# Kernel optimization log

Hardware: AMD Instinct MI355X
Metric: run time of the kernel (lower is better)

The kernel has to match this reference:

```python
"""Two-layer interleaved hybrid decoder trunk (causal).

Layer i uses token mixer (i mod 2): even layers use dilated sliding-window
attention (LongNet-style mixture of dilations) with a shared T5 relative-position
bias, odd layers use an S5-style complex-diagonal state-space layer. Each mixer
branch is Mamba-style gated: its input projection also produces a SiLU gate of
the branch width that multiplies the branch output before the output projection.
Sandwich RMSNorm: x <- x + RMSNorm_post(mixer(RMSNorm_pre(x))).

Inputs:  x (BATCH, SEQ, D_MODEL) float32 plus parameters (see setup_inputs).
Output:  (BATCH, SEQ, D_MODEL).
"""
import math
import jax, jax.numpy as jnp
from jax import lax

D_MODEL = 1024
BATCH = 8
SEQ = 2048
DEPTH = 2

N_MIXERS = 2
HEAD_DIM = 64
ATTN_HEADS = D_MODEL // HEAD_DIM
ATTN_WIDTH = ATTN_HEADS * HEAD_DIM
DILATED_GROUPS = ((128, 1), (512, 4), (2048, 16))
N_GROUPS_A = len(DILATED_GROUPS)
ATTN_IN_COLS = 3 * N_GROUPS_A * ATTN_WIDTH + ATTN_WIDTH
REL_BUCKETS = 32
REL_MAX_DIST = 2048
SSM_WIDTH = D_MODEL
SSM_GROUP = 16
SSM_N_GROUPS = SSM_WIDTH // SSM_GROUP
SSM_STATE = 64
N_ATTN_LAYERS = (DEPTH + 1) // 2
N_SSM_LAYERS = DEPTH // 2
EPS = 1e-6
NEG = -1e30


def rms_norm(x, g):
    xf = x.astype(jnp.float32)
    y = xf * lax.rsqrt(jnp.mean(xf * xf, axis=-1, keepdims=True) + EPS) * g.astype(jnp.float32)
    return y.astype(x.dtype)


def t5_bucket(dist):
    """Causal T5 bucketing of non-negative int32 distances into REL_BUCKETS buckets."""
    max_exact = REL_BUCKETS // 2
    n = jnp.maximum(dist, 1).astype(jnp.float32)
    large = max_exact + (jnp.log(n / max_exact) / math.log(REL_MAX_DIST / max_exact)
                         * (REL_BUCKETS - max_exact)).astype(jnp.int32)
    large = jnp.minimum(large, REL_BUCKETS - 1)
    return jnp.where(dist < max_exact, dist, large)


def dilated_group_attention(q, k, v, rel_bias, window, dilation):
    """Causal dilated sliding window: query t attends to t - j*dilation, j = 0..window/dilation.
    q,k,v: (B, S, H, E). Returns output (B, S, H, E) and log-sum-exp (B, S, H)."""
    B, S, H, E = q.shape
    steps = window // dilation
    blk = steps
    L = S // dilation
    nb = -(-L // blk)
    Lp = nb * blk

    def to_sub(t):
        t = t.reshape(B, L, dilation, H, E)
        return jnp.pad(t, ((0, 0), (0, Lp - L), (0, 0), (0, 0), (0, 0)))

    qs = to_sub(q).reshape(B, nb, blk, dilation, H, E)
    front = ((0, 0), (blk, 0), (0, 0), (0, 0), (0, 0))
    ks = jnp.pad(to_sub(k), front).reshape(B, nb + 1, blk, dilation, H, E)
    vs = jnp.pad(to_sub(v), front).reshape(B, nb + 1, blk, dilation, H, E)
    kw = jnp.concatenate([ks[:, :-1], ks[:, 1:]], axis=2)
    vw = jnp.concatenate([vs[:, :-1], vs[:, 1:]], axis=2)

    i = jnp.arange(blk)[:, None]
    j = jnp.arange(2 * blk)[None, :]
    back = blk + i - j
    band = (back >= 0) & (back <= steps)
    valid = band[None] & ((jnp.arange(nb)[:, None, None] > 0) | (j[None] >= blk))
    bias = rel_bias[t5_bucket(jnp.maximum(back, 0) * dilation)]
    bias = jnp.transpose(bias, (2, 0, 1)).astype(jnp.float32)

    scale = HEAD_DIM ** -0.5
    logits = jnp.einsum('bnqrhe,bnkrhe->bnrhqk', qs, kw,
                        preferred_element_type=jnp.float32) * scale + bias
    logits = jnp.where(valid[None, :, None, None], logits, NEG)
    lse = jax.nn.logsumexp(logits, axis=-1)
    p = jnp.exp(logits - lse[..., None])
    o = jnp.einsum('bnrhqk,bnkrhe->bnqrhe', p.astype(v.dtype), vw)
    o = o.reshape(B, Lp, dilation, H, E)[:, :L].reshape(B, S, H, E)
    lse = jnp.transpose(lse, (0, 1, 4, 2, 3)).reshape(B, Lp, dilation, H)[:, :L].reshape(B, S, H)
    return o, lse


def dilated_attention_mixer(h, w_in, w_out, rel_bias):
    B, S, _ = h.shape
    proj = h @ w_in
    n_qkv = 3 * N_GROUPS_A * ATTN_WIDTH
    qkv = proj[..., :n_qkv].reshape(B, S, 3, N_GROUPS_A, ATTN_HEADS, HEAD_DIM)
    z = proj[..., n_qkv:]
    outs, lses = [], []
    for g, (window, dilation) in enumerate(DILATED_GROUPS):
        o, l = dilated_group_attention(qkv[:, :, 0, g], qkv[:, :, 1, g], qkv[:, :, 2, g],
                                       rel_bias, window, dilation)
        outs.append(o)
        lses.append(l)
    wts = jax.nn.softmax(jnp.stack(lses), axis=0)
    o = jnp.sum(wts[..., None] * jnp.stack(outs).astype(jnp.float32), axis=0)
    o = o.reshape(B, S, ATTN_WIDTH).astype(h.dtype)
    return (o * jax.nn.silu(z)) @ w_out


def s5_scan(u, a_re, a_im, log_dt, b_re, b_im, c_re, c_im, d_skip):
    """Grouped MIMO complex-diagonal SSM, ZOH discretised. u: (B, S, SSM_WIDTH)."""
    B, S, _ = u.shape
    f = jnp.float32
    uf = u.astype(f).reshape(B, S, SSM_N_GROUPS, SSM_GROUP)
    A = lax.complex(a_re.astype(f), a_im.astype(f))
    dt = jnp.exp(log_dt.astype(f))[:, None]
    a_bar = jnp.exp(A * dt)
    Bm = lax.complex(b_re.astype(f), b_im.astype(f))
    b_bar = ((a_bar - 1.0) / A)[..., None] * Bm
    bu = jnp.einsum('bsgc,gpc->bsgp', uf.astype(jnp.complex64), b_bar)
    a_elems = jnp.broadcast_to(a_bar, bu.shape)

    def combine(left, right):
        return (right[0] * left[0], right[0] * left[1] + right[1])

    _, states = lax.associative_scan(combine, (a_elems, bu), axis=1)
    Cm = lax.complex(c_re.astype(f), c_im.astype(f))
    y = jnp.einsum('bsgp,gcp->bsgc', states, Cm).real
    y = y + d_skip.astype(f).reshape(SSM_N_GROUPS, SSM_GROUP) * uf
    return y.reshape(B, S, SSM_WIDTH).astype(u.dtype)


def s5_mixer(h, w_in, a_re, a_im, log_dt, b_re, b_im, c_re, c_im, d_skip, w_glu, b_glu, w_out):
    proj = h @ w_in
    u, z = proj[..., :SSM_WIDTH], proj[..., SSM_WIDTH:]
    y = s5_scan(u, a_re, a_im, log_dt, b_re, b_im, c_re, c_im, d_skip)
    g = jax.nn.gelu(y)
    y = g * jax.nn.sigmoid(g @ w_glu + b_glu)
    return (y * jax.nn.silu(z)) @ w_out


def setup_inputs(seed: int = 0) -> dict:
    key = jax.random.key(seed)
    ks = jax.random.split(key, 24)
    nrm = jax.random.normal
    f = jnp.float32
    NA, NS, D = N_ATTN_LAYERS, N_SSM_LAYERS, D_MODEL
    G, P, C, E = SSM_N_GROUPS, SSM_STATE, SSM_GROUP, SSM_WIDTH
    x = nrm(ks[0], (BATCH, SEQ, D), f)
    rel_bias = 0.5 * nrm(ks[1], (REL_BUCKETS, ATTN_HEADS), f)
    attn_pre_norm = 1.0 + 0.05 * nrm(ks[2], (NA, D), f)
    attn_w_in = nrm(ks[3], (NA, D, ATTN_IN_COLS), f) * D ** -0.5
    attn_w_out = nrm(ks[4], (NA, ATTN_WIDTH, D), f) * ATTN_WIDTH ** -0.5
    attn_post_norm = 1.0 + 0.05 * nrm(ks[5], (NA, D), f)
    ssm_pre_norm = 1.0 + 0.05 * nrm(ks[6], (NS, D), f)
    ssm_w_in = nrm(ks[7], (NS, D, 2 * E), f) * D ** -0.5
    ssm_a_re = -0.5 + 0.01 * nrm(ks[8], (NS, G, P), f)
    ssm_a_im = math.pi * jnp.arange(P, dtype=f)[None, None, :] + 0.01 * nrm(ks[9], (NS, G, P), f)
    ssm_log_dt = jax.random.uniform(ks[10], (NS, G), f, math.log(1e-3), math.log(1e-1))
    ssm_b_re = nrm(ks[11], (NS, G, P, C), f) * (2 * C) ** -0.5
    ssm_b_im = nrm(ks[12], (NS, G, P, C), f) * (2 * C) ** -0.5
    ssm_c_re = nrm(ks[13], (NS, G, C, P), f) * (2 * P) ** -0.5
    ssm_c_im = nrm(ks[14], (NS, G, C, P), f) * (2 * P) ** -0.5
    ssm_d = nrm(ks[15], (NS, E), f)
    ssm_w_glu = nrm(ks[16], (NS, E, E), f) * E ** -0.5
    ssm_b_glu = 0.02 * nrm(ks[17], (NS, E), f)
    ssm_w_out = nrm(ks[18], (NS, E, D), f) * E ** -0.5
    ssm_post_norm = 1.0 + 0.05 * nrm(ks[19], (NS, D), f)
    return {"x": x, "rel_bias": rel_bias,
            "attn_pre_norm": attn_pre_norm, "attn_w_in": attn_w_in,
            "attn_w_out": attn_w_out, "attn_post_norm": attn_post_norm,
            "ssm_pre_norm": ssm_pre_norm, "ssm_w_in": ssm_w_in,
            "ssm_a_re": ssm_a_re, "ssm_a_im": ssm_a_im, "ssm_log_dt": ssm_log_dt,
            "ssm_b_re": ssm_b_re, "ssm_b_im": ssm_b_im,
            "ssm_c_re": ssm_c_re, "ssm_c_im": ssm_c_im, "ssm_d": ssm_d,
            "ssm_w_glu": ssm_w_glu, "ssm_b_glu": ssm_b_glu,
            "ssm_w_out": ssm_w_out, "ssm_post_norm": ssm_post_norm}


def reference(x, rel_bias, attn_pre_norm, attn_w_in, attn_w_out, attn_post_norm,
              ssm_pre_norm, ssm_w_in, ssm_a_re, ssm_a_im, ssm_log_dt,
              ssm_b_re, ssm_b_im, ssm_c_re, ssm_c_im, ssm_d,
              ssm_w_glu, ssm_b_glu, ssm_w_out, ssm_post_norm):
    for i in range(DEPTH):
        j = i // N_MIXERS
        if i % N_MIXERS == 0:
            h = rms_norm(x, attn_pre_norm[j])
            h = dilated_attention_mixer(h, attn_w_in[j], attn_w_out[j], rel_bias)
            x = x + rms_norm(h, attn_post_norm[j])
        else:
            h = rms_norm(x, ssm_pre_norm[j])
            h = s5_mixer(h, ssm_w_in[j], ssm_a_re[j], ssm_a_im[j], ssm_log_dt[j],
                         ssm_b_re[j], ssm_b_im[j], ssm_c_re[j], ssm_c_im[j], ssm_d[j],
                         ssm_w_glu[j], ssm_b_glu[j], ssm_w_out[j])
            x = x + rms_norm(h, ssm_post_norm[j])
    return x
```

## Files before the change

kernel.hip:

```cpp
#include <hip/hip_runtime.h>
#include <cstdio>
#include <cstdint>

#ifndef MK_N_LAUNCHES
#define MK_N_LAUNCHES 1
#endif
#define OPT_GEMM_IN 1
#define OPT_GEMM_AO 1
#define OPT_GEMM_SI 1
#define OPT_GEMM_GLU 1
#define OPT_GEMM_SO 1
#define OPT_ATTN 1
#define OPT_SCAN 1

#define GAS __attribute__((address_space(1)))
#define LAS __attribute__((address_space(3)))
typedef unsigned short bf16;
typedef short bf16x8 __attribute__((ext_vector_type(8)));
typedef float f32x4 __attribute__((ext_vector_type(4)));
typedef float f32x16 __attribute__((ext_vector_type(16)));
typedef unsigned u32x4 __attribute__((ext_vector_type(4)));
typedef unsigned u32x2 __attribute__((ext_vector_type(2)));
typedef GAS unsigned gu32;

constexpr int BATCH = 8, SEQ = 2048, D = 1024, M = BATCH * SEQ;
constexpr int NIN = 10240;
constexpr int HM = M / 2;
constexpr int NPH = 12;
constexpr int N_LAUNCHES = MK_N_LAUNCHES;
constexpr float EPS = 1e-6f;
constexpr float LOG2E = 1.4426950408889634f;
constexpr float C2 = 0.125f * LOG2E;

constexpr size_t MiB = 1u << 20;
constexpr size_t WS_CTL = 0, CTL_ZERO_BYTES = 1 * MiB;
constexpr size_t WS_WT_IN = 2 * MiB, WS_WT_AO = 22 * MiB, WS_WT_SI = 24 * MiB, WS_WT_GLU = 28 * MiB, WS_WT_SO = 30 * MiB;
constexpr size_t WS_W1 = 32 * MiB, WS_WY = 36 * MiB;
constexpr size_t WS_SMALL = 48 * MiB;
constexpr size_t WS_OG = 49 * MiB;
constexpr size_t WS_Q = 81 * MiB, WS_K = 129 * MiB, WS_VT = 177 * MiB, WS_SZ = 225 * MiB;
constexpr size_t WS_H2 = 81 * MiB;
constexpr size_t WS_XN2 = 145 * MiB, WS_UG = 177 * MiB, WS_SZ2 = 209 * MiB;
constexpr size_t WS_GB = 81 * MiB, WS_Y2 = 113 * MiB, WS_H3 = 145 * MiB;
constexpr size_t WS_END = 256 * MiB;
constexpr int SM_LAM = 0;
constexpr int SM_LAMT = SM_LAM + 64 * 64 * 2;
// ... 222 lines not shown
                const float ex = expf(xr), sh = sinf(0.5f * yi), nr = expm1f(xr) * cs - 2.f * sh * sh, ni = ex * sn, den = are * are + aim * aim;
                ff[2 * tid] = (nr * are + ni * aim) / den; ff[2 * tid + 1] = (ni * are - nr * aim) / den; }
            for (int i = tid; i < 16 * 64; i += 512) { const int c = i >> 6, p = i & 63; cc[2 * i] = P_c_re[(g * 16 + c) * 64 + p]; cc[2 * i + 1] = P_c_im[(g * 16 + c) * 64 + p]; }
            __syncthreads();
            for (int i = tid; i < 64 * 16; i += 512) { const int p = i >> 4; const float br = P_b_re[g * 1024 + i], bi = P_b_im[g * 1024 + i], fr = ff[2 * p], fi = ff[2 * p + 1];
                bb[2 * i] = fr * br - fi * bi; bb[2 * i + 1] = fr * bi + fi * br; }
            __syncthreads();
            for (int i = tid; i < 4096; i += 512) { const int l = i >> 8, co = (i >> 4) & 15, ci = i & 15; float acc = 0.f;
                for (int p = 0; p < 64; ++p) { const float cr = cc[2 * (co * 64 + p)], cim = cc[2 * (co * 64 + p) + 1], lr = lam[2 * (l * 64 + p)], li = lam[2 * (l * 64 + p) + 1], br = bb[2 * (p * 16 + ci)], bi = bb[2 * (p * 16 + ci) + 1];
                    acc += cr * (lr * br - li * bi) - cim * (lr * bi + li * br); }
                if (l == 0 && co == ci) acc += P_dskip[g * 16 + co];
                kt[i] = acc; }
            __syncthreads();
            bf16* W1 = WSB(WS_W1) + (size_t)g * 128 * 256; bf16* WY = WSB(WS_WY) + (size_t)g * 256 * 384;
            for (int rr = tid; rr < 128 * 32; rr += 512) { const int n = rr >> 5, k0 = (rr & 31) * 8, s_ = k0 >> 4, c0 = k0 & 15, p = n & 63, im = n >> 6;
                const float lr = lam[2 * ((15 - s_) * 64 + p)], li = lam[2 * ((15 - s_) * 64 + p) + 1]; float v[8];
#pragma unroll
                for (int e = 0; e < 8; ++e) { const float br = bb[2 * (p * 16 + c0 + e)], bi = bb[2 * (p * 16 + c0 + e) + 1]; v[e] = im ? (lr * bi + li * br) : (lr * br - li * bi); }
                u32x4 o; o.x = pk2(v[0], v[1]); o.y = pk2(v[2], v[3]); o.z = pk2(v[4], v[5]); o.w = pk2(v[6], v[7]); *(GAS u32x4*)(W1 + (size_t)n * 256 + k0) = o; }
            for (int rr = tid; rr < 256 * 48; rr += 512) { const int n = rr / 48, k0 = (rr % 48) * 8, tau = n >> 4, co = n & 15; float v[8];
                if (k0 < 256) { const int s_ = k0 >> 4, ci0 = k0 & 15;
#pragma unroll
                    for (int e = 0; e < 8; ++e) v[e] = (tau >= s_) ? kt[((tau - s_) * 16 + co) * 16 + ci0 + e] : 0.f;
                } else {
#pragma unroll
                    for (int e = 0; e < 8; ++e) { const int kk = k0 - 256 + e, p = kk & 63, im = kk >> 6;
                        const float cr = cc[2 * (co * 64 + p)], cim = cc[2 * (co * 64 + p) + 1], lr = lam[2 * ((tau + 1) * 64 + p)], li = lam[2 * ((tau + 1) * 64 + p) + 1];
                        v[e] = im ? -(cr * li + cim * lr) : (cr * lr - cim * li); } }
                u32x4 o; o.x = pk2(v[0], v[1]); o.y = pk2(v[2], v[3]); o.z = pk2(v[4], v[5]); o.w = pk2(v[6], v[7]); *(GAS u32x4*)(WY + (size_t)n * 384 + k0) = o; }
        }
    }
}

template <class Epi> __device__ __forceinline__ void naive_gemm(Frame& F, const bf16* A, const bf16* Bt, int Mrows, int N, int K, const Epi& epi) {
    const int ntn = N / 32, nt = (Mrows / 32) * ntn;
    const int gw = blockIdx.x * 8 + F.wave, NGW = F.G * 8;
    const int r32 = lane_id() & 31, hi = lane_id() >> 5;
    for (int tile = gw; tile < nt; tile += NGW) {
        const int tm = tile / ntn, tn = tile % ntn;
        f32x16 acc = {};
        const bf16* ap = A + (size_t)(tm * 32 + r32) * K + hi * 8;
        const bf16* bp = Bt + (size_t)(tn * 32 + r32) * K + hi * 8;
#pragma unroll 4
        for (int k = 0; k < K; k += 16) {
            const bf16x8 a = *(const GAS bf16x8*)(ap + k); const bf16x8 b = *(const GAS bf16x8*)(bp + k);
            acc = __builtin_amdgcn_mfma_f32_32x32x16_bf16(a, b, acc, 0, 0, 0);
        }
#pragma unroll
        for (int r = 0; r < 16; ++r) epi(tm * 32 + (r & 3) + 8 * (r >> 2) + 4 * hi, tn * 32 + r32, acc[r]);
    }
}
struct EnInProj {
    bf16 *Qh, *Kh, *VTh, *SZh;
    __device__ __forceinline__ void operator()(int m, int n, float v) const {
        const int bl = m >> 11, t = m & 2047;
        if (n < 9216) {
            const int tq = n / 3072, rem = n % 3072, g = rem >> 10, hh = (rem >> 6) & 15, e = rem & 63, sh = 2 * g;
            const int row = (t & ((1 << sh) - 1)) * (2048 >> sh) + (t >> sh);
            const size_t hb = (size_t)((bl * 3 + g) * 16 + hh);
            if (tq == 0) Qh[(hb * 2048 + row) * 64 + e] = (bf16)f2bf(v * C2);
            else if (tq == 1) Kh[(hb * 2048 + row) * 64 + e] = (bf16)f2bf(v);
            else VTh[(hb * 64 + e) * 2048 + row] = (bf16)f2bf(v);
        } else SZh[(size_t)m * 1024 + (n - 9216)] = (bf16)f2bf(silu_f(v));
    }
};
struct EnF32 { float* out; __device__ __forceinline__ void operator()(int m, int n, float v) const { out[(size_t)m * 1024 + n] = v; } };
struct EnSsmIn {
    bf16 *UG, *SZ2;
    __device__ __forceinline__ void operator()(int m, int n, float v) const {
        if (n < 1024) { const int g = n >> 4, c = n & 15, b = m >> 11, t = m & 2047; UG[((size_t)(b * 64 + g) * 2048 + t) * 16 + c] = (bf16)f2bf(v); }
        else SZ2[(size_t)m * 1024 + (n - 1024)] = (bf16)f2bf(silu_f(v));
    }
};
struct EnGlu {
    const bf16 *GB, *SZ2; const float* bglu; bf16* Y2;
    __device__ __forceinline__ void operator()(int m, int n, float v) const {
        const size_t o = (size_t)m * 1024 + n; const float gv = bf2f(GB[o]);
        Y2[o] = (bf16)f2bf(gv * sigmoid_f(v + bglu[n]) * bf2f(SZ2[o]));
    }
};

namespace pg8 {
constexpr int BM = 256, BK = 64, HALF = 128, HTB = HALF * BK * 2, STAGE_BYTES = 8 * HTB, NXCD = 8, WGM = 8;
__host__ __device__ __forceinline__ int lds_byte(int r, int c) { const int st = (r >> 4) * 2 + (c >> 5), rr = r & 15, cc = c & 31, ob = rr * 64 + cc * 2; return st * 1024 + (ob ^ (((ob >> 9) & 1) << 5)); }
__host__ __device__ __forceinline__ void stage_rc(int b, int& R, int& C) { const int st = b / 1024, sb = b % 1024, swz = sb ^ (((sb >> 9) & 1) << 5); R = (st >> 1) * 16 + swz / 64; C = (st & 1) * 32 + (swz % 64) / 2; }
__host__ __device__ __forceinline__ int perm32(int rho) { const int n = rho >> 4, i = rho & 15; return 8 * (i >> 2) + 4 * n + (i & 3); }
struct Unit { int pm, pn; };
struct StaticOrder {
    int nM, nN, nwg, G, c;
    __host__ __device__ void init(int M_, int N_, int G_, int c_) { nM = M_ / BM; nN = N_ / BM; nwg = nM * nN; G = G_; c = c_; }
    __host__ __device__ bool next(int i, Unit& u) const {
        const long L = (long)i * G + c; if (L >= nwg) return false;
        int wgid = (int)L; { const int q = nwg / NXCD, r = nwg % NXCD, xcd = wgid % NXCD, off = wgid / NXCD; wgid = (xcd < r ? xcd * (q + 1) : r * (q + 1) + (xcd - r) * q) + off; }
        const int nig = WGM * nN, gid = wgid / nig, fm = gid * WGM, gsz = (nM - fm) < WGM ? (nM - fm) : WGM;
        u.pm = fm + ((wgid % nig) % gsz); u.pn = (wgid % nig) / gsz; return true;
// ... 19 lines not shown
    __device__ __forceinline__ int brow(int kind, int cl) const { return kind == 0 ? cl : (kind == 1 ? 4 * (cl & 31) + (cl >> 5) : 16 * (cl & 7) + (cl >> 3)); }
};

struct EpiF32 {
    static constexpr bool PERM = false;
    float* C; int ldc;
    __device__ __forceinline__ void operator()(const f32x4 (&acc)[2][2][4][2], const Unit& u, int wr, int wc, int fr, int fq) const {
        const int row0 = u.pm * BM + wr * 64 + fr, col0 = u.pn * BM + wc * 32 + 4 * fq;
#pragma unroll
        for (int ai = 0; ai < 2; ++ai)
#pragma unroll
            for (int m = 0; m < 4; ++m) { float* rowp = C + (size_t)(row0 + ai * HALF + m * 16) * ldc + col0;
#pragma unroll
                for (int bj = 0; bj < 2; ++bj)
#pragma unroll
                    for (int n = 0; n < 2; ++n) *(f32x4*)(rowp + bj * HALF + n * 16) = acc[ai][bj][m][n]; }
    }
};
struct EpiInProj {
    static constexpr bool PERM = true;
    bf16 *Qh, *Kh, *VTh, *SZh;
    __device__ __forceinline__ void operator()(const f32x4 (&acc)[2][2][4][2], const Unit& u, int wr, int wc, int fr, int fq) const {
        if (u.pn < 24) {
            const int tq = u.pn >= 12 ? 1 : 0, pnn = u.pn - 12 * tq, g = pnn >> 2, sh = 2 * g, hq = (pnn & 3) * 4;
            const float sc = tq ? 1.f : C2; bf16* base = tq ? Kh : Qh;
#pragma unroll
            for (int ai = 0; ai < 2; ++ai)
#pragma unroll
                for (int m = 0; m < 4; ++m) {
                    const int rowl = u.pm * BM + ai * HALF + wr * 64 + m * 16 + fr, bl = rowl >> 11, t = rowl & 2047;
                    const int row = (t & ((1 << sh) - 1)) * (2048 >> sh) + (t >> sh);
#pragma unroll
                    for (int bj = 0; bj < 2; ++bj) { const int c8 = bj * HALF + wc * 32 + 8 * fq, hh = hq + (c8 >> 6), e0 = c8 & 63;
                        bf16* dst = base + ((size_t)((bl * 3 + g) * 16 + hh) * 2048 + row) * 64 + e0;
                        *(u32x4*)dst = pack8(acc[ai][bj][m][0] * sc, acc[ai][bj][m][1] * sc); } }
        } else if (u.pn < 36) {
            const int pv = u.pn - 24, g = pv >> 2, hq = (pv & 3) * 4, bl = u.pm >> 3, t0 = (u.pm & 7) * 256;
#pragma unroll
            for (int ai = 0; ai < 2; ++ai)
#pragma unroll
                for (int m = 0; m < 4; ++m) {
                    const int r = ai * HALF + wr * 64 + m * 16 + fr, hh = hq + (r >> 6), e = r & 63;
                    bf16* rowp = VTh + ((size_t)((bl * 3 + g) * 16 + hh) * 64 + e) * 2048;
#pragma unroll
                    for (int bj = 0; bj < 2; ++bj) { const int th = t0 + HALF * bj;
                        const int pos = g == 0 ? th + 32 * wc + 8 * fq : (g == 1 ? wc * 512 + (th >> 2) + 8 * fq : (4 * wc + fq) * 128 + (th >> 4));
                        *(u32x4*)(rowp + pos) = pack8(acc[ai][bj][m][0], acc[ai][bj][m][1]); } }
        } else {
#pragma unroll
            for (int ai = 0; ai < 2; ++ai)
#pragma unroll
                for (int m = 0; m < 4; ++m) {
                    const int rowl = u.pm * BM + ai * HALF + wr * 64 + m * 16 + fr;
#pragma unroll
                    for (int bj = 0; bj < 2; ++bj) { const int col = (u.pn - 36) * BM + bj * HALF + wc * 32 + 8 * fq;
                        f32x4 v0 = acc[ai][bj][m][0], v1 = acc[ai][bj][m][1];
#pragma unroll
                        for (int j = 0; j < 4; ++j) { v0[j] = silu_f(v0[j]); v1[j] = silu_f(v1[j]); }
                        *(u32x4*)(SZh + (size_t)rowl * 1024 + col) = pack8(v0, v1); } }
        }
    }
};
struct EpiSsmIn {
    static constexpr bool PERM = true;
    bf16 *UG, *SZ2;
    __device__ __forceinline__ void operator()(const f32x4 (&acc)[2][2][4][2], const Unit& u, int wr, int wc, int fr, int fq) const {
#pragma unroll
        for (int ai = 0; ai < 2; ++ai)
#pragma unroll
            for (int m = 0; m < 4; ++m) {
                const int row = u.pm * BM + ai * HALF + wr * 64 + m * 16 + fr, b = row >> 11, t = row & 2047;
#pragma unroll
                for (int bj = 0; bj < 2; ++bj) { const int col = u.pn * BM + bj * HALF + wc * 32 + 8 * fq;
                    f32x4 v0 = acc[ai][bj][m][0], v1 = acc[ai][bj][m][1];
                    if (u.pn < 4) { const int g = col >> 4, c0 = col & 15; *(u32x4*)(UG + ((size_t)(b * 64 + g) * 2048 + t) * 16 + c0) = pack8(v0, v1); }
                    else {
#pragma unroll
                        for (int j = 0; j < 4; ++j) { v0[j] = silu_f(v0[j]); v1[j] = silu_f(v1[j]); }
                        *(u32x4*)(SZ2 + (size_t)row * 1024 + (col - 1024)) = pack8(v0, v1); } } }
    }
// ... 97 lines not shown
                for (int m = 0; m < 4; ++m)
#pragma unroll
                    for (int n = 0; n < 2; ++n) acc[a][b][m][n] = (f32x4){0.f, 0.f, 0.f, 0.f};
        cur = nxt; cA = nA; cB = nB; ckind = nkind; ++ui;
        if constexpr (ALIGN_EPI) { if (wr == 1) PG8_BAR; }
    }
    PG8_WAIT_V(0);
    if constexpr (!ALIGN_EPI) { if (wr == 0) PG8_BAR; }
    PG8_BAR;
#undef PG8_SET_VOFFB
#undef PG8_SA
#undef PG8_SB
#undef PG8_STAGE
#undef PG8_LDA
#undef PG8_LDB
#undef PG8_MMA
#undef PG8_WAIT_V
#undef PG8_WAIT_L
#undef PG8_BAR
#undef PG8_SCHED
}
}

namespace att {
constexpr int AT_OL = 0, AT_LSE = 131072, AT_TAB = 135168;
constexpr float NEGV = -1e30f;
__device__ __forceinline__ int swap23(int i) { return (i & ~12) | ((i & 4) << 1) | ((i & 8) >> 1); }
__device__ __forceinline__ float swapmax(float m) { return fmaxf(m, __shfl_xor(m, 32)); }
__device__ __forceinline__ float swapsum(float m) { return m + __shfl_xor(m, 32); }
typedef float f32x2_t __attribute__((ext_vector_type(2))); typedef __bf16 bf16x2_t __attribute__((ext_vector_type(2)));
__device__ __forceinline__ unsigned cvtpk(float lo, float hi) { f32x2_t v = {lo, hi}; bf16x2_t b = __builtin_convertvector(v, bf16x2_t); return __builtin_bit_cast(unsigned, b); }
__device__ __forceinline__ int olds_off(int row, int col8) { return row * 128 + ((col8 ^ ((row ^ (row >> 4)) & 15)) << 3); }

__device__ __forceinline__ void task(const bf16* Qp, const bf16* Kp, const bf16* Vp, int m0, const LAS float* tab, int lane, f32x16& o0, f32x16& o1, float& mrow, float& lrow) {
    const int q = lane & 31, hi = lane >> 5;
    const int jmin = m0 >= 128 ? 0 : ((128 - m0) >> 5);
    bf16x8 qf[4];
    { const bf16* qrow = Qp + (size_t)(m0 + q) * 64 + hi * 8;
#pragma unroll
      for (int ks = 0; ks < 4; ++ks) qf[ks] = *(const GAS bf16x8*)(qrow + 16 * ks); }
    const bf16* krow = Kp + ((ptrdiff_t)(m0 - 128 + swap23(q))) * 64 + hi * 8;
    bf16x8 kf[5][4];
#pragma unroll
    for (int j = 0; j < 5; ++j) if (j >= jmin) {
#pragma unroll
        for (int ks = 0; ks < 4; ++ks) kf[j][ks] = *(const GAS bf16x8*)(krow + j * 32 * 64 + 16 * ks); }
    f32x16 s[5];
#pragma unroll
    for (int j = 0; j < 5; ++j) {
#pragma unroll
        for (int r = 0; r < 16; ++r) s[j][r] = 0.f;
        if (j >= jmin) {
#pragma unroll
            for (int ks = 0; ks < 4; ++ks) s[j] = __builtin_amdgcn_mfma_f32_32x32x16_bf16(kf[j][ks], qf[ks], s[j], 0, 0, 0); } }
    __builtin_amdgcn_sched_barrier(0);
    const bf16* vrow = Vp + (size_t)q * 2048 + (m0 - 128) + 8 * hi;
    bf16x8 vf[5][2][2];
#pragma unroll
    for (int j = 0; j < 5; ++j) if (j >= jmin) {
#pragma unroll
        for (int s2 = 0; s2 < 2; ++s2) { vf[j][s2][0] = *(const GAS bf16x8*)(vrow + 32 * j + 16 * s2); vf[j][s2][1] = *(const GAS bf16x8*)(vrow + 32 * 2048 + 32 * j + 16 * s2); } }
    const LAS float* tb = tab + (4 + q - 8 * hi);
    float mx = -3e38f;
#pragma unroll
    for (int j = 0; j < 5; ++j) if (j >= jmin) {
#pragma unroll
        for (int r = 0; r < 16; ++r) { const int cr = (r & 3) + 4 * ((r >> 2) & 1) + 16 * (r >> 3); s[j][r] += tb[155 - 32 * j - cr]; mx = fmaxf(mx, s[j][r]); } }
    mx = swapmax(mx);
    float ls = 0.f;
#pragma unroll
    for (int j = 0; j < 5; ++j) if (j >= jmin) {
#pragma unroll
        for (int r = 0; r < 16; ++r) { const float p = __builtin_amdgcn_exp2f(s[j][r] - mx); s[j][r] = p; ls += p; } }
    ls = swapsum(ls);
#pragma unroll
    for (int r = 0; r < 16; ++r) { o0[r] = 0.f; o1[r] = 0.f; }
#pragma unroll
    for (int j = 0; j < 5; ++j) if (j >= jmin) {
#pragma unroll
        for (int s2 = 0; s2 < 2; ++s2) {
            u32x4 pw; pw.x = cvtpk(s[j][8 * s2 + 0], s[j][8 * s2 + 1]); pw.y = cvtpk(s[j][8 * s2 + 2], s[j][8 * s2 + 3]); pw.z = cvtpk(s[j][8 * s2 + 4], s[j][8 * s2 + 5]); pw.w = cvtpk(s[j][8 * s2 + 6], s[j][8 * s2 + 7]);
            const bf16x8 pf = __builtin_bit_cast(bf16x8, pw);
            o0 = __builtin_amdgcn_mfma_f32_32x32x16_bf16(vf[j][s2][0], pf, o0, 0, 0, 0);
            o1 = __builtin_amdgcn_mfma_f32_32x32x16_bf16(vf[j][s2][1], pf, o1, 0, 0, 0); } }
    mrow = mx; lrow = ls;
}

__device__ __forceinline__ void attn_phase(Frame& F, CArgs args, int half) {
    int lane_ = lane_id(); asm volatile("" : "+v"(lane_));
    const int lane = lane_, wave = F.wave, q = lane & 31, hi = lane >> 5;
    LAS unsigned char* lds = F.lds;
    LAS float* tabs = (LAS float*)(lds + AT_TAB);
    LAS float* lses = (LAS float*)(lds + AT_LSE);
    for (int u = blockIdx.x; u < 256; u += F.G) {
        const int c = u & 3, hh = (u >> 2) & 15, bl = u >> 6;
        for (int i = (F.wave * 64 + lane_id()); i < 3 * 192; i += 512) { const int g = i / 192, idx = i % 192, dist = idx - 31;
            tabs[i] = (dist >= 0 && dist <= 128) ? P_small[SM_BIAS + (g * 16 + hh) * 192 + dist] : NEGV; }
        __syncthreads();
        for (int tk = wave; tk < 32; tk += 8) {
            const int g = tk < 16 ? 2 : 1, k = tk & 15;
            const int r_ = g == 2 ? k : (k >> 2), a = g == 2 ? 0 : (k & 3);
            const int sh = 2 * g, L = 2048 >> sh;
            const int m0 = g == 2 ? 32 * c : 128 * c + 32 * a;
            const size_t hb = (size_t)((bl * 3 + g) * 16 + hh);
            const bf16* Qp = P_Qh + (hb * 2048 + (size_t)r_ * L) * 64; const bf16* Kp = P_Kh + (hb * 2048 + (size_t)r_ * L) * 64; const bf16* Vp = P_VTh + hb * 64 * 2048 + (size_t)r_ * L;
            f32x16 o0, o1; float mr, lr;
            task(Qp, Kp, Vp, m0, tabs + g * 192, lane, o0, o1, mr, lr);
            const float inv = 1.f / lr;
            const int row = g == 2 ? 16 * q + r_ : 4 * (32 * a + q) + r_;
            LAS unsigned char* ob = lds + AT_OL + (g == 2 ? 65536 : 0);
#pragma unroll
            for (int d0 = 0; d0 < 2; ++d0)
#pragma unroll
                for (int r4 = 0; r4 < 4; ++r4) { const f32x16& o = d0 ? o1 : o0;
                    u32x2 w; w.x = cvtpk(o[4 * r4] * inv, o[4 * r4 + 1] * inv); w.y = cvtpk(o[4 * r4 + 2] * inv, o[4 * r4 + 3] * inv);
                    *(LAS u32x2*)(ob + olds_off(row, 8 * d0 + 2 * r4 + hi)) = w; }
            if (hi == 0) lses[(g == 2 ? 512 : 0) + row] = mr + log2f(lr);
        }
        __syncthreads();
        for (int j0 = wave; j0 < 16; j0 += 8) {
            const size_t hb = (size_t)((bl * 3 + 0) * 16 + hh);
            const bf16* Qp = P_Qh + hb * 2048 * 64; const bf16* Kp = P_Kh + hb * 2048 * 64; const bf16* Vp = P_VTh + hb * 64 * 2048;
            f32x16 o0, o1; float mr, lr;
            task(Qp, Kp, Vp, 512 * c + 32 * j0, tabs, lane, o0, o1, mr, lr);
            const int row = 32 * j0 + q;
            const float l0 = mr + log2f(lr), l1 = lses[row], l2 = lses[512 + row];
            const float mt = fmaxf(fmaxf(l0, l1), l2);
            float w0 = __builtin_amdgcn_exp2f(l0 - mt), w1 = __builtin_amdgcn_exp2f(l1 - mt), w2 = __builtin_amdgcn_exp2f(l2 - mt);
            const float wi = 1.f / (w0 + w1 + w2); w0 *= wi / lr; w1 *= wi; w2 *= wi;
            const size_t ml = (size_t)bl * 2048 + 512 * c + row;
            const bf16* szp = P_SZh + ml * 1024 + hh * 64; bf16* ogp = P_OG + ((size_t)half * HM + ml) * 1024 + hh * 64;
#pragma unroll
            for (int d0 = 0; d0 < 2; ++d0)
#pragma unroll
                for (int r4 = 0; r4 < 4; ++r4) { const f32x16& o = d0 ? o1 : o0; const int col8 = 8 * d0 + 2 * r4 + hi;
                    const u32x2 a1 = *(const LAS u32x2*)(lds + AT_OL + olds_off(row, col8)), a2 = *(const LAS u32x2*)(lds + AT_OL + 65536 + olds_off(row, col8));
                    const u32x2 zz = *(const GAS u32x2*)(szp + 4 * col8);
                    float v[4];
#pragma unroll
                    for (int e = 0; e < 4; ++e) {
                        const unsigned x1 = e < 2 ? a1.x : a1.y, x2 = e < 2 ? a2.x : a2.y, xz = e < 2 ? zz.x : zz.y;
                        const float f1 = __builtin_bit_cast(float, (e & 1) ? (x1 & 0xffff0000u) : (x1 << 16)), f2 = __builtin_bit_cast(float, (e & 1) ? (x2 & 0xffff0000u) : (x2 << 16));
                        const float fz = __builtin_bit_cast(float, (e & 1) ? (xz & 0xffff0000u) : (xz << 16));
                        v[e] = (w0 * o[4 * r4 + e] + w1 * f1 + w2 * f2) * fz; }
                    u32x2 w; w.x = cvtpk(v[0], v[1]); w.y = cvtpk(v[2], v[3]);
                    *(GAS u32x2*)(ogp + 4 * col8) = w; }
        }
        __syncthreads();
    }
}
}

namespace s5 {
constexpr int SU = 0, UROW = 528, SS = 67584;
__device__ __forceinline__ void scan_phase(Frame& F, CArgs args) {
    const int lane = lane_id(), wave = F.wave, q = lane & 31, hi = lane >> 5, tid = wave * 64 + lane;
    LAS unsigned char* lds = F.lds;
// ... 46 lines not shown
            }
        }
        __syncthreads();
        {
#pragma unroll 1
            for (int cb = 0; cb < 4; ++cb) { f32x16 acc = {};
                const int crow_ = 32 * cb + q;
                const LAS unsigned char* ap = lds + SU + crow_ * UROW + 16 * hi;
#pragma unroll
                for (int ks = 0; ks < 16; ++ks) if (ks <= 2 * nb3 + 1) { const bf16x8 a = *(const LAS bf16x8*)(ap + 32 * ks); acc = __builtin_amdgcn_mfma_f32_32x32x16_bf16(a, wy[ks], acc, 0, 0, 0); }
                const LAS unsigned char* xp = lds + SS + crow_ * 512;
#pragma unroll
                for (int k2 = 0; k2 < 8; ++k2) { const bf16x8 a = *(const LAS bf16x8*)(xp + (((2 * k2 + hi) ^ (crow_ & 15)) << 4)); acc = __builtin_amdgcn_mfma_f32_32x32x16_bf16(a, wy[16 + k2], acc, 0, 0, 0); }
                const int tau = 2 * nb3 + (q >> 4), co = q & 15;
#pragma unroll
                for (int r = 0; r < 16; ++r) { const int chunk = 32 * cb + (r & 3) + 8 * (r >> 2) + 4 * hi;
                    P_GB[((size_t)b * 2048 + 16 * chunk + tau) * 1024 + g * 16 + co] = (bf16)f2bf(gelu_tanh_f(acc[r])); } }
        }
        __syncthreads();
    }
}
}

__device__ __forceinline__ void naive_attn(Frame& F, CArgs args, int half) {
    const int gw = blockIdx.x * 8 + F.wave, NGW = F.G * 8, lane = lane_id();
    const float* bias = P_small + SM_BIAS;
    for (int it = gw; it < 4 * 2048 * 16; it += NGW) {
        const int hh = it & 15, t = (it >> 4) & 2047, bl = it >> 15;
        float og[3], lse[3];
#pragma unroll
        for (int g = 0; g < 3; ++g) {
            const int sh = 2 * g, L = 2048 >> sh, r_ = t & ((1 << sh) - 1), m_ = t >> sh;
            const size_t hb = (size_t)((bl * 3 + g) * 16 + hh);
            const size_t rowq = hb * 2048 + r_ * L + m_;
            const float qe = bf2f(P_Qh[rowq * 64 + lane]);
            float s0 = -INFINITY, s1 = -INFINITY, s2 = -INFINITY;
            const int jmax = m_ < 128 ? m_ : 128;
            const float* bt = bias + (g * 16 + hh) * 192;
            for (int j = 0; j <= jmax; ++j) {
                const float kv = bf2f(P_Kh[(rowq - j) * 64 + lane]);
                const float tot = wave_sum(qe * kv) + bt[j];
                if (j < 64) { if (lane == j) s0 = tot; } else if (j < 128) { if (lane == j - 64) s1 = tot; } else { if (lane == 0) s2 = tot; }
            }
            const float mx = wave_max(fmaxf(fmaxf(s0, s1), s2));
            const float p0 = exp2f(s0 - mx), p1 = exp2f(s1 - mx), p2 = exp2f(s2 - mx);
            const float sum = wave_sum(p0 + p1 + p2);
            float o = 0.f;
            const bf16* vp = P_VTh + (hb * 64 + lane) * 2048 + r_ * L + m_;
            for (int j = 0; j <= jmax; ++j) {
                const float pj = __shfl(j < 64 ? p0 : (j < 128 ? p1 : p2), j & 63);
                o += pj * bf2f(vp[-j]);
            }
            og[g] = o / sum; lse[g] = mx + log2f(sum);
        }
        const float mx = fmaxf(fmaxf(lse[0], lse[1]), lse[2]);
        const float w0 = exp2f(lse[0] - mx), w1 = exp2f(lse[1] - mx), w2 = exp2f(lse[2] - mx);
        const float o = (w0 * og[0] + w1 * og[1] + w2 * og[2]) / (w0 + w1 + w2);
        const size_t ml = (size_t)bl * 2048 + t;
        const float sz = bf2f(P_SZh[ml * 1024 + hh * 64 + lane]);
        P_OG[((size_t)half * HM + ml) * 1024 + hh * 64 + lane] = (bf16)f2bf(o * sz);
    }
}

__device__ __forceinline__ void naive_scan(Frame& F, CArgs args) {
    const int gw = blockIdx.x * 8 + F.wave, NGW = F.G * 8, lane = lane_id();
    for (int it = gw; it < 8 * 64; it += NGW) {
        const int g = it & 63, b = it >> 6;
        const int gp = g * 64 + lane;
        const float lr = P_small[SM_LAM + 2 * gp], li = P_small[SM_LAM + 2 * gp + 1];
        float xr = 0.f, xi = 0.f;
        const bf16* up = P_UG + (size_t)(b * 64 + g) * 2048 * 16;
        const float dsk = P_dskip[g * 16 + (lane & 15)];
        float bbr[16], bbi[16], ccr[16], cci[16];
#pragma unroll
        for (int c = 0; c < 16; ++c) { bbr[c] = P_small[SM_BBAR + (gp * 16 + c) * 2]; bbi[c] = P_small[SM_BBAR + (gp * 16 + c) * 2 + 1];
            ccr[c] = P_c_re[(g * 16 + c) * 64 + lane]; cci[c] = P_c_im[(g * 16 + c) * 64 + lane]; }
        for (int t = 0; t < 2048; ++t) {
            float bur = 0.f, bui = 0.f;
            float uown = 0.f;
#pragma unroll
            for (int c = 0; c < 16; ++c) {
                const float u = bf2f(up[t * 16 + c]);
                bur += bbr[c] * u; bui += bbi[c] * u;
                if ((lane & 15) == c) uown = u;
// ... 42 lines not shown
        const GAS f32x4* g1 = (const GAS f32x4*)P_ssm_post + lane;
        f32x4 v[4]; float s = 0.f;
#pragma unroll
        for (int j = 0; j < 4; ++j) { v[j] = hr[64 * j]; s += (v[j].x * v[j].x + v[j].y * v[j].y) + (v[j].z * v[j].z + v[j].w * v[j].w); }
        const float rs = 1.f / sqrtf(wave_sum(s) * (1.f / D) + EPS);
#pragma unroll
        for (int j = 0; j < 4; ++j) o[64 * j] = o[64 * j] + v[j] * rs * g1[64 * j];
    }
}

__global__ void __launch_bounds__(512, 2) mk_fwd(Args kargs_unused) {
    CArgs args = (CArgs)__builtin_amdgcn_kernarg_segment_ptr();
    extern __shared__ __attribute__((aligned(16))) unsigned char lds[];
    Frame F;
    F.lds = (LAS unsigned char*)lds;
    F.wave = __builtin_amdgcn_readfirstlane(threadIdx.x >> 6);
    F.G = gridDim.x;
    gu32* ctl = (gu32*)(args->ws + WS_CTL);
    volatile LAS unsigned* MISC = (volatile LAS unsigned*)(F.lds + MISC_OFF);
    for (int u = (F.wave * 64 + lane_id()); u < (LDS_BYTES - LDSCTL_OFF) / 4; u += 512) ((LAS unsigned*)(F.lds + LDSCTL_OFF))[u] = 0u;
    __syncthreads();
    XcdBarrier bar; bar.bar = (unsigned*)(ctl + CW_BAR); bar.x = 0; bar.st = nullptr;
    if (N_LAUNCHES == 1) bar = xcd_barrier_post((unsigned*)(ctl + CW_BAR), MISC + 8, F.wave);
    const int lo = args->ph_lo, hi = args->ph_hi; (void)lo; (void)hi;
#define OPQ() asm volatile("" : "+s"(args))
#if MK_N_LAUNCHES == 1
#define IN(k) true
#define SEAM(k) xcd_barrier(bar, F.wave)
#else
#define IN(k) (lo <= (k) && (k) < hi)
#define SEAM(k) do { if (IN(k) && IN((k) + 1)) xcd_barrier(bar, F.wave); } while (0)
#endif

    if (IN(0)) { OPQ(); p0_prologue(F, args); } SEAM(0);
    for (int half = 0; half < 2; ++half) {
        if (IN(1 + 2 * half)) { OPQ();
#if OPT_GEMM_IN
            pg8::ProbInProj P{P_XN + (size_t)half * HM * D, P_Wt_in, D}; pg8::StaticOrder S; S.init(HM, NIN, F.G, (int)blockIdx.x);
            pg8::EpiInProj E{P_Qh, P_Kh, P_VTh, P_SZh}; pg8::gemm_phase<pg8::EpiInProj, pg8::ProbInProj, true>(F.lds, F.wave, P, S, E);
#else
            EnInProj E{P_Qh, P_Kh, P_VTh, P_SZh}; naive_gemm(F, P_XN + (size_t)half * HM * D, P_Wt_in, HM, NIN, D, E);
#endif
        } SEAM(1 + 2 * half);
        if (IN(2 + 2 * half)) { OPQ();
#if OPT_ATTN
            att::attn_phase(F, args, half);
#else
            naive_attn(F, args, half);
#endif
        } SEAM(2 + 2 * half);
    }
    if (IN(5)) { OPQ();
#if OPT_GEMM_AO
        pg8::ProbPlain P{P_OG, P_Wt_ao, D}; pg8::StaticOrder S; S.init(M, D, F.G, (int)blockIdx.x);
        pg8::EpiF32 E{P_H2, D}; pg8::gemm_phase<pg8::EpiF32, pg8::ProbPlain, false>(F.lds, F.wave, P, S, E);
#else
        EnF32 E{P_H2}; naive_gemm(F, P_OG, P_Wt_ao, M, D, D, E);
#endif
    } SEAM(5);
    if (IN(6)) { OPQ(); row_pass1(F, args); } SEAM(6);
    if (IN(7)) { OPQ();
#if OPT_GEMM_SI
        pg8::ProbPlain P{P_XN2, P_Wt_si, D}; pg8::StaticOrder S; S.init(M, 2 * D, F.G, (int)blockIdx.x);
        pg8::EpiSsmIn E{P_UG, P_SZ2}; pg8::gemm_phase<pg8::EpiSsmIn, pg8::ProbPlain, true>(F.lds, F.wave, P, S, E);
#else
        EnSsmIn E{P_UG, P_SZ2}; naive_gemm(F, P_XN2, P_Wt_si, M, 2 * D, D, E);
#endif
    } SEAM(7);
    if (IN(8)) { OPQ();
#if OPT_SCAN
        s5::scan_phase(F, args);
#else
        naive_scan(F, args);
#endif
    } SEAM(8);
    if (IN(9)) { OPQ();
#if OPT_GEMM_GLU
        pg8::ProbPlain P{P_GB, P_Wt_glu, D}; pg8::StaticOrder S; S.init(M, D, F.G, (int)blockIdx.x);
        pg8::EpiGlu E{P_GB, P_SZ2, P_b_glu, P_Y2}; pg8::gemm_phase<pg8::EpiGlu, pg8::ProbPlain, false>(F.lds, F.wave, P, S, E);
#else
        EnGlu E{P_GB, P_SZ2, P_b_glu, P_Y2}; naive_gemm(F, P_GB, P_Wt_glu, M, D, D, E);
#endif
    } SEAM(9);
    if (IN(10)) { OPQ();
#if OPT_GEMM_SO
        pg8::ProbPlain P{P_Y2, P_Wt_so, D}; pg8::StaticOrder S; S.init(M, D, F.G, (int)blockIdx.x);
        pg8::EpiF32 E{P_H3, D}; pg8::gemm_phase<pg8::EpiF32, pg8::ProbPlain, false>(F.lds, F.wave, P, S, E);
#else
        EnF32 E{P_H3}; naive_gemm(F, P_Y2, P_Wt_so, M, D, D, E);
#endif
    } SEAM(10);
    if (IN(11)) { OPQ(); row_pass2(F, args); }
#undef IN
#undef SEAM
}

extern "C" void kernel_launch(void* const* d_in, const int* in_sizes, int n_in, void* d_out, int out_size, void* d_ws, size_t ws_size, hipStream_t stream) {
    static int grid = 0;
    if (grid == 0) {
        if (n_in != 20 || out_size != M * D || ws_size < WS_END) { fprintf(stderr, "kernel_launch: unexpected shapes n_in %d out %d ws %zu\n", n_in, out_size, ws_size); grid = -1; return; }
        int dev = 0, cus = 0, per_cu = 0;
        if (hipGetDevice(&dev) != hipSuccess || hipDeviceGetAttribute(&cus, hipDeviceAttributeMultiprocessorCount, dev) != hipSuccess) { grid = -1; return; }
        if (hipFuncSetAttribute((const void*)mk_fwd, hipFuncAttributeMaxDynamicSharedMemorySize, LDS_BYTES) != hipSuccess) { fprintf(stderr, "kernel_launch: hipFuncSetAttribute failed\n"); grid = -1; return; }
        if (hipOccupancyMaxActiveBlocksPerMultiprocessor(&per_cu, (const void*)mk_fwd, 512, LDS_BYTES) != hipSuccess || per_cu < 1) { fprintf(stderr, "kernel_launch: occupancy query says %d\n", per_cu); per_cu = 1; }
        (void)hipGetLastError();
        grid = cus;
    }
    if (grid < 0) return;
    (void)hipMemsetAsync((char*)d_ws + WS_CTL, 0, CTL_ZERO_BYTES, stream);
    Args a{};
    for (int i = 0; i < 20; ++i) a.in[i] = (const float*)d_in[i];
    a.out = (float*)d_out; a.ws = (unsigned char*)d_ws;
    for (int li = 0; li < N_LAUNCHES; ++li) {
        a.ph_lo = (N_LAUNCHES == 1) ? 0 : li; a.ph_hi = (N_LAUNCHES == 1) ? NPH : li + 1; a.li = li;
        hipLaunchKernelGGL(mk_fwd, dim3(grid), dim3(512), LDS_BYTES, stream, a);
    }
}
// ... 1 lines not shown
```

Baseline: 935.9 us.

## Store Q/K/V in MFMA fragment-tiled layouts so attention loads contiguous vectors

Changes the in-projection epilogue to write Q and K in a 32-row-block, fragment-ordered layout (K with a pre-applied slot swizzle) and V transposed in 8-position chunks. The attention task then loads each operand with lane-contiguous 16-byte reads instead of strided row/column gathers. The naive reference paths are updated to match. A PROBE_DUP macro that can repeat individual phases for timing is also added; it defaults to off. The epilogue stores become more scattered, which may cost some write efficiency in the GEMM.

```diff
diff --git a/kernel.hip b/kernel.hip
--- a/kernel.hip
+++ b/kernel.hip
@@ -12,6 +12,10 @@
 #define OPT_GEMM_SO 1
 #define OPT_ATTN 1
 #define OPT_SCAN 1
+#ifndef PROBE_DUP
+#define PROBE_DUP 0
+#endif
+#define REP(k) for (int rep_ = 0; rep_ < 1 + ((PROBE_DUP >> (k)) & 1); ++rep_)
 
 #define GAS __attribute__((address_space(1)))
 #define LAS __attribute__((address_space(3)))
@@ -300,6 +304,10 @@
     }
 }
 
+__device__ __forceinline__ int sw23(int i) { return (i & ~12) | ((i & 4) << 1) | ((i & 8) >> 1); }
+__device__ __forceinline__ int qk_off(int pos, int e, int isK) { const int slot = isK ? sw23(pos & 31) : (pos & 31); return (((((pos >> 5) * 4 + (e >> 4)) * 2 + ((e >> 3) & 1)) * 32 + slot) << 3) + (e & 7); }
+__device__ __forceinline__ int vt_off(int pos, int e) { return ((((pos >> 3) << 6) + e) << 3) + (pos & 7); }
+
 template <class Epi> __device__ __forceinline__ void naive_gemm(Frame& F, const bf16* A, const bf16* Bt, int Mrows, int N, int K, const Epi& epi) {
     const int ntn = N / 32, nt = (Mrows / 32) * ntn;
     const int gw = blockIdx.x * 8 + F.wave, NGW = F.G * 8;
@@ -326,9 +334,9 @@
             const int tq = n / 3072, rem = n % 3072, g = rem >> 10, hh = (rem >> 6) & 15, e = rem & 63, sh = 2 * g;
             const int row = (t & ((1 << sh) - 1)) * (2048 >> sh) + (t >> sh);
             const size_t hb = (size_t)((bl * 3 + g) * 16 + hh);
-            if (tq == 0) Qh[(hb * 2048 + row) * 64 + e] = (bf16)f2bf(v * C2);
-            else if (tq == 1) Kh[(hb * 2048 + row) * 64 + e] = (bf16)f2bf(v);
-            else VTh[(hb * 64 + e) * 2048 + row] = (bf16)f2bf(v);
+            if (tq == 0) Qh[hb * 131072 + qk_off(row, e, 0)] = (bf16)f2bf(v * C2);
+            else if (tq == 1) Kh[hb * 131072 + qk_off(row, e, 1)] = (bf16)f2bf(v);
+            else VTh[hb * 131072 + vt_off(row, e)] = (bf16)f2bf(v);
         } else SZh[(size_t)m * 1024 + (n - 9216)] = (bf16)f2bf(silu_f(v));
     }
 };
@@ -414,7 +422,7 @@
                     const int row = (t & ((1 << sh) - 1)) * (2048 >> sh) + (t >> sh);
 #pragma unroll
                     for (int bj = 0; bj < 2; ++bj) { const int c8 = bj * HALF + wc * 32 + 8 * fq, hh = hq + (c8 >> 6), e0 = c8 & 63;
-                        bf16* dst = base + ((size_t)((bl * 3 + g) * 16 + hh) * 2048 + row) * 64 + e0;
+                        bf16* dst = base + (size_t)((bl * 3 + g) * 16 + hh) * 131072 + qk_off(row, e0, tq);
                         *(u32x4*)dst = pack8(acc[ai][bj][m][0] * sc, acc[ai][bj][m][1] * sc); } }
         } else if (u.pn < 36) {
             const int pv = u.pn - 24, g = pv >> 2, hq = (pv & 3) * 4, bl = u.pm >> 3, t0 = (u.pm & 7) * 256;
@@ -423,11 +431,11 @@
 #pragma unroll
                 for (int m = 0; m < 4; ++m) {
                     const int r = ai * HALF + wr * 64 + m * 16 + fr, hh = hq + (r >> 6), e = r & 63;
-                    bf16* rowp = VTh + ((size_t)((bl * 3 + g) * 16 + hh) * 64 + e) * 2048;
+                    bf16* rowp = VTh + (size_t)((bl * 3 + g) * 16 + hh) * 131072 + e * 8;
 #pragma unroll
                     for (int bj = 0; bj < 2; ++bj) { const int th = t0 + HALF * bj;
                         const int pos = g == 0 ? th + 32 * wc + 8 * fq : (g == 1 ? wc * 512 + (th >> 2) + 8 * fq : (4 * wc + fq) * 128 + (th >> 4));
-                        *(u32x4*)(rowp + pos) = pack8(acc[ai][bj][m][0], acc[ai][bj][m][1]); } }
+                        *(u32x4*)(rowp + (pos >> 3) * 512) = pack8(acc[ai][bj][m][0], acc[ai][bj][m][1]); } }
         } else {
 #pragma unroll
             for (int ai = 0; ai < 2; ++ai)
@@ -591,19 +599,19 @@
 __device__ __forceinline__ unsigned cvtpk(float lo, float hi) { f32x2_t v = {lo, hi}; bf16x2_t b = __builtin_convertvector(v, bf16x2_t); return __builtin_bit_cast(unsigned, b); }
 __device__ __forceinline__ int olds_off(int row, int col8) { return row * 128 + ((col8 ^ ((row ^ (row >> 4)) & 15)) << 3); }
 
-__device__ __forceinline__ void task(const bf16* Qp, const bf16* Kp, const bf16* Vp, int m0, const LAS float* tab, int lane, f32x16& o0, f32x16& o1, float& mrow, float& lrow) {
+__device__ __forceinline__ void task(const bf16* Qb, const bf16* Kb, const bf16* Vb, int pos0, int m0, const LAS float* tab, int lane, f32x16& o0, f32x16& o1, float& mrow, float& lrow) {
     const int q = lane & 31, hi = lane >> 5;
     const int jmin = m0 >= 128 ? 0 : ((128 - m0) >> 5);
     bf16x8 qf[4];
-    { const bf16* qrow = Qp + (size_t)(m0 + q) * 64 + hi * 8;
-#pragma unroll
-      for (int ks = 0; ks < 4; ++ks) qf[ks] = *(const GAS bf16x8*)(qrow + 16 * ks); }
-    const bf16* krow = Kp + ((ptrdiff_t)(m0 - 128 + swap23(q))) * 64 + hi * 8;
+    { const bf16* qp = Qb + (size_t)(pos0 >> 5) * 2048 + lane * 8;
+#pragma unroll
+      for (int ks = 0; ks < 4; ++ks) qf[ks] = *(const GAS bf16x8*)(qp + ks * 512); }
+    const bf16* kp = Kb + ((ptrdiff_t)(pos0 >> 5) - 4) * 2048 + lane * 8;
     bf16x8 kf[5][4];
 #pragma unroll
     for (int j = 0; j < 5; ++j) if (j >= jmin) {
 #pragma unroll
-        for (int ks = 0; ks < 4; ++ks) kf[j][ks] = *(const GAS bf16x8*)(krow + j * 32 * 64 + 16 * ks); }
+        for (int ks = 0; ks < 4; ++ks) kf[j][ks] = *(const GAS bf16x8*)(kp + j * 2048 + ks * 512); }
     f32x16 s[5];
 #pragma unroll
     for (int j = 0; j < 5; ++j) {
@@ -613,12 +621,12 @@
 #pragma unroll
             for (int ks = 0; ks < 4; ++ks) s[j] = __builtin_amdgcn_mfma_f32_32x32x16_bf16(kf[j][ks], qf[ks], s[j], 0, 0, 0); } }
     __builtin_amdgcn_sched_barrier(0);
-    const bf16* vrow = Vp + (size_t)q * 2048 + (m0 - 128) + 8 * hi;
+    const bf16* vrow = Vb + ((ptrdiff_t)((pos0 - 128) >> 3) + hi) * 512 + q * 8;
     bf16x8 vf[5][2][2];
 #pragma unroll
     for (int j = 0; j < 5; ++j) if (j >= jmin) {
 #pragma unroll
-        for (int s2 = 0; s2 < 2; ++s2) { vf[j][s2][0] = *(const GAS bf16x8*)(vrow + 32 * j + 16 * s2); vf[j][s2][1] = *(const GAS bf16x8*)(vrow + 32 * 2048 + 32 * j + 16 * s2); } }
+        for (int s2 = 0; s2 < 2; ++s2) { vf[j][s2][0] = *(const GAS bf16x8*)(vrow + (4 * j + 2 * s2) * 512); vf[j][s2][1] = *(const GAS bf16x8*)(vrow + (4 * j + 2 * s2) * 512 + 256); } }
     const LAS float* tb = tab + (4 + q - 8 * hi);
     float mx = -3e38f;
 #pragma unroll
@@ -662,9 +670,8 @@
             const int sh = 2 * g, L = 2048 >> sh;
             const int m0 = g == 2 ? 32 * c : 128 * c + 32 * a;
             const size_t hb = (size_t)((bl * 3 + g) * 16 + hh);
-            const bf16* Qp = P_Qh + (hb * 2048 + (size_t)r_ * L) * 64; const bf16* Kp = P_Kh + (hb * 2048 + (size_t)r_ * L) * 64; const bf16* Vp = P_VTh + hb * 64 * 2048 + (size_t)r_ * L;
             f32x16 o0, o1; float mr, lr;
-            task(Qp, Kp, Vp, m0, tabs + g * 192, lane, o0, o1, mr, lr);
+            task(P_Qh + hb * 131072, P_Kh + hb * 131072, P_VTh + hb * 131072, r_ * L + m0, m0, tabs + g * 192, lane, o0, o1, mr, lr);
             const float inv = 1.f / lr;
             const int row = g == 2 ? 16 * q + r_ : 4 * (32 * a + q) + r_;
             LAS unsigned char* ob = lds + AT_OL + (g == 2 ? 65536 : 0);
@@ -679,9 +686,8 @@
         __syncthreads();
         for (int j0 = wave; j0 < 16; j0 += 8) {
             const size_t hb = (size_t)((bl * 3 + 0) * 16 + hh);
-            const bf16* Qp = P_Qh + hb * 2048 * 64; const bf16* Kp = P_Kh + hb * 2048 * 64; const bf16* Vp = P_VTh + hb * 64 * 2048;
             f32x16 o0, o1; float mr, lr;
-            task(Qp, Kp, Vp, 512 * c + 32 * j0, tabs, lane, o0, o1, mr, lr);
+            task(P_Qh + hb * 131072, P_Kh + hb * 131072, P_VTh + hb * 131072, 512 * c + 32 * j0, 512 * c + 32 * j0, tabs, lane, o0, o1, mr, lr);
             const int row = 32 * j0 + q;
             const float l0 = mr + log2f(lr), l1 = lses[row], l2 = lses[512 + row];
             const float mt = fmaxf(fmaxf(l0, l1), l2);
@@ -794,13 +800,13 @@
         for (int g = 0; g < 3; ++g) {
             const int sh = 2 * g, L = 2048 >> sh, r_ = t & ((1 << sh) - 1), m_ = t >> sh;
             const size_t hb = (size_t)((bl * 3 + g) * 16 + hh);
-            const size_t rowq = hb * 2048 + r_ * L + m_;
-            const float qe = bf2f(P_Qh[rowq * 64 + lane]);
+            const int posq = r_ * L + m_;
+            const float qe = bf2f(P_Qh[hb * 131072 + qk_off(posq, lane, 0)]);
             float s0 = -INFINITY, s1 = -INFINITY, s2 = -INFINITY;
             const int jmax = m_ < 128 ? m_ : 128;
             const float* bt = bias + (g * 16 + hh) * 192;
             for (int j = 0; j <= jmax; ++j) {
-                const float kv = bf2f(P_Kh[(rowq - j) * 64 + lane]);
+                const float kv = bf2f(P_Kh[hb * 131072 + qk_off(posq - j, lane, 1)]);
                 const float tot = wave_sum(qe * kv) + bt[j];
                 if (j < 64) { if (lane == j) s0 = tot; } else if (j < 128) { if (lane == j - 64) s1 = tot; } else { if (lane == 0) s2 = tot; }
             }
@@ -808,10 +814,10 @@
             const float p0 = exp2f(s0 - mx), p1 = exp2f(s1 - mx), p2 = exp2f(s2 - mx);
             const float sum = wave_sum(p0 + p1 + p2);
             float o = 0.f;
-            const bf16* vp = P_VTh + (hb * 64 + lane) * 2048 + r_ * L + m_;
+            const bf16* vp = P_VTh + hb * 131072;
             for (int j = 0; j <= jmax; ++j) {
                 const float pj = __shfl(j < 64 ? p0 : (j < 128 ? p1 : p2), j & 63);
-                o += pj * bf2f(vp[-j]);
+                o += pj * bf2f(vp[vt_off(posq - j, lane)]);
             }
             og[g] = o / sum; lse[g] = mx + log2f(sum);
         }
@@ -920,9 +926,10 @@
 #define SEAM(k) do { if (IN(k) && IN((k) + 1)) xcd_barrier(bar, F.wave); } while (0)
 #endif
 
-    if (IN(0)) { OPQ(); p0_prologue(F, args); } SEAM(0);
+    if (IN(0)) REP(0) { OPQ(); p0_prologue(F, args); } SEAM(0);
+#pragma unroll
     for (int half = 0; half < 2; ++half) {
-        if (IN(1 + 2 * half)) { OPQ();
+        if (IN(1 + 2 * half)) REP(1) { OPQ();
 #if OPT_GEMM_IN
             pg8::ProbInProj P{P_XN + (size_t)half * HM * D, P_Wt_in, D}; pg8::StaticOrder S; S.init(HM, NIN, F.G, (int)blockIdx.x);
             pg8::EpiInProj E{P_Qh, P_Kh, P_VTh, P_SZh}; pg8::gemm_phase<pg8::EpiInProj, pg8::ProbInProj, true>(F.lds, F.wave, P, S, E);
@@ -930,7 +937,7 @@
             EnInProj E{P_Qh, P_Kh, P_VTh, P_SZh}; naive_gemm(F, P_XN + (size_t)half * HM * D, P_Wt_in, HM, NIN, D, E);
 #endif
         } SEAM(1 + 2 * half);
-        if (IN(2 + 2 * half)) { OPQ();
+        if (IN(2 + 2 * half)) REP(2) { OPQ();
 #if OPT_ATTN
             att::attn_phase(F, args, half);
 #else
@@ -938,7 +945,7 @@
 #endif
         } SEAM(2 + 2 * half);
     }
-    if (IN(5)) { OPQ();
+    if (IN(5)) REP(5) { OPQ();
 #if OPT_GEMM_AO
         pg8::ProbPlain P{P_OG, P_Wt_ao, D}; pg8::StaticOrder S; S.init(M, D, F.G, (int)blockIdx.x);
         pg8::EpiF32 E{P_H2, D}; pg8::gemm_phase<pg8::EpiF32, pg8::ProbPlain, false>(F.lds, F.wave, P, S, E);
@@ -946,8 +953,8 @@
         EnF32 E{P_H2}; naive_gemm(F, P_OG, P_Wt_ao, M, D, D, E);
 #endif
     } SEAM(5);
-    if (IN(6)) { OPQ(); row_pass1(F, args); } SEAM(6);
-    if (IN(7)) { OPQ();
+    if (IN(6)) REP(6) { OPQ(); row_pass1(F, args); } SEAM(6);
+    if (IN(7)) REP(7) { OPQ();
 #if OPT_GEMM_SI
         pg8::ProbPlain P{P_XN2, P_Wt_si, D}; pg8::StaticOrder S; S.init(M, 2 * D, F.G, (int)blockIdx.x);
         pg8::EpiSsmIn E{P_UG, P_SZ2}; pg8::gemm_phase<pg8::EpiSsmIn, pg8::ProbPlain, true>(F.lds, F.wave, P, S, E);
@@ -955,14 +962,14 @@
         EnSsmIn E{P_UG, P_SZ2}; naive_gemm(F, P_XN2, P_Wt_si, M, 2 * D, D, E);
 #endif
     } SEAM(7);
-    if (IN(8)) { OPQ();
+    if (IN(8)) REP(8) { OPQ();
 #if OPT_SCAN
         s5::scan_phase(F, args);
 #else
         naive_scan(F, args);
 #endif
     } SEAM(8);
-    if (IN(9)) { OPQ();
+    if (IN(9)) REP(9) { OPQ();
 #if OPT_GEMM_GLU
         pg8::ProbPlain P{P_GB, P_Wt_glu, D}; pg8::StaticOrder S; S.init(M, D, F.G, (int)blockIdx.x);
         pg8::EpiGlu E{P_GB, P_SZ2, P_b_glu, P_Y2}; pg8::gemm_phase<pg8::EpiGlu, pg8::ProbPlain, false>(F.lds, F.wave, P, S, E);
@@ -970,7 +977,7 @@
         EnGlu E{P_GB, P_SZ2, P_b_glu, P_Y2}; naive_gemm(F, P_GB, P_Wt_glu, M, D, D, E);
 #endif
     } SEAM(9);
-    if (IN(10)) { OPQ();
+    if (IN(10)) REP(10) { OPQ();
 #if OPT_GEMM_SO
         pg8::ProbPlain P{P_Y2, P_Wt_so, D}; pg8::StaticOrder S; S.init(M, D, F.G, (int)blockIdx.x);
         pg8::EpiF32 E{P_H3, D}; pg8::gemm_phase<pg8::EpiF32, pg8::ProbPlain, false>(F.lds, F.wave, P, S, E);
```

New measurement: 884.6 us. -5.5%, faster.
